# Kernel tuning notes

Hardware: AMD Instinct MI355X
Metric: run time of the kernel (lower is better)

The kernel has to match this reference:

```python
"""Two layers of a hybrid diffusion / flow-matching trunk (parallel gated branches:
bidirectional chunkwise retention, multi-head latent attention, Fourier channel-group
mixing; each branch SiLU-gated Mamba-style, merged by per-channel sigmoid gates, one
output projection, adaLN modulation, context as an un-noised prefix of the same trunk).

Inputs:
  x_prompt    (BATCH, SEQ, D_MODEL)            context tokens of new requests (group i)
  x_sample    (DEC_BATCH, DEC_SEQ, D_MODEL)    noisy latent tokens on a GRID_W-wide grid (group ii)
  cache_ckv   (DEC_BATCH, DEPTH, PAST_LEN, KV_LORA)   cached normalised MLA KV latents of the context
  cache_krope (DEC_BATCH, DEPTH, PAST_LEN, D_ROPE)    cached MLA decoupled rotary keys of the context (no position)
  state_ret   (DEC_BATCH, DEPTH, 2, H_RET, DK_RET, DV_RET)  final context retention states (fwd, bwd)
  c           (DEC_BATCH, D_MODEL)   conditioning vector of the denoising requests
  c_ctx       (D_MODEL,)             learned conditioning vector of context tokens
  followed by the per-layer weights (leading dim DEPTH) and the final norm gain.

Returns the tuple (y_prompt, y_sample, new_ckv, new_krope, new_ret):
  y_prompt  (BATCH, SEQ, D_MODEL)
  y_sample  (DEC_BATCH, DEC_SEQ, D_MODEL)
  new_ckv   (BATCH, DEPTH, SEQ, KV_LORA)
  new_krope (BATCH, DEPTH, SEQ, D_ROPE)
  new_ret   (BATCH, DEPTH, 2, H_RET, DK_RET, DV_RET)
"""
import jax, jax.numpy as jnp
from jax import lax
import numpy as np

D_MODEL = 1024
BATCH = 32
SEQ = 256
DEPTH = 2
DEC_BATCH = 4
DEC_SEQ = 1024
PAST_LEN = 512

GRID_W = 64
EPS = 1e-6
H_RET = 4
DK_RET = 64
DV_RET = 128
RET_W = H_RET * DV_RET
RET_CHUNK = 64
H_MLA = 8
Q_LORA = 384
KV_LORA = 256
D_NOPE = 64
D_ROPE = 32
D_VMLA = 64
MLA_W = H_MLA * D_VMLA
ROPE_BASE = 10000.0
Q_BLOCK = 128
F_GROUPS = 4
F_GROUP_W = 128
FOURIER_W = F_GROUPS * F_GROUP_W
N_BRANCH = 3
BRANCH_W = 512
SPLITS = [H_RET * DK_RET, H_RET * DK_RET, RET_W, RET_W,
          Q_LORA, KV_LORA, D_ROPE, MLA_W,
          FOURIER_W, FOURIER_W,
          N_BRANCH * D_MODEL]
IN_W = 256 + 256 + 512 + 512 + 384 + 256 + 32 + 512 + 512 + 512 + 3 * D_MODEL


def rms_norm(x, g):
    xf = x.astype(jnp.float32)
    y = xf * lax.rsqrt(jnp.mean(xf * xf, axis=-1, keepdims=True) + EPS)
    return (y * g.astype(jnp.float32)).astype(x.dtype)


def head_norm(o):
    of = o.astype(jnp.float32)
    mu = jnp.mean(of, axis=-1, keepdims=True)
    var = jnp.mean((of - mu) ** 2, axis=-1, keepdims=True)
    return ((of - mu) * lax.rsqrt(var + EPS)).astype(o.dtype)


def axial_rope(x):
    T = x.shape[1]
    rows = T // GRID_W
    row = jnp.repeat(jnp.arange(rows), GRID_W)
    col = jnp.tile(jnp.arange(GRID_W), rows)
    half = D_ROPE // 2
    nfreq = half // 2
    inv = ROPE_BASE ** (-jnp.arange(nfreq, dtype=jnp.float32) / nfreq)

    def rot(xa, pos):
        ang = pos.astype(jnp.float32)[:, None] * inv[None, :]
        cos = jnp.cos(ang)[None, :, None, :]
        sin = jnp.sin(ang)[None, :, None, :]
        x1, x2 = xa[..., :nfreq], xa[..., nfreq:]
        return jnp.concatenate([x1 * cos - x2 * sin, x1 * sin + x2 * cos], axis=-1)

    xf = x.astype(jnp.float32)
    out = jnp.concatenate([rot(xf[..., :half], row), rot(xf[..., half:], col)], axis=-1)
    return out.astype(x.dtype)


def retention_dir(q, k, v, log_gamma, s0):
    B, T, H, dk = q.shape
    dv = v.shape[-1]
    C = RET_CHUNK
    n = T // C
    dt = q.dtype
    lg = log_gamma.astype(jnp.float32)
    i = jnp.arange(C, dtype=jnp.float32)
    diff = i[:, None] - i[None, :]
    dmask = jnp.where(diff[None] >= 0,
                      jnp.exp(jnp.maximum(diff, 0.0)[None] * lg[:, None, None]), 0.0).astype(dt)
    xi = jnp.exp((i[:, None] + 1.0) * lg[None, :]).astype(dt)
    zeta = jnp.exp((C - 1.0 - i)[:, None] * lg[None, :]).astype(dt)
    chunk_decay = jnp.exp(C * lg).astype(dt)
    qc = q.reshape(B, n, C, H, dk)
    kc = k.reshape(B, n, C, H, dk)
    vc = v.reshape(B, n, C, H, dv)
    scores = jnp.einsum('bnihd,bnjhd->bnhij', qc, kc) * dmask[None, None]
    o_intra = jnp.einsum('bnhij,bnjhe->bnihe', scores, vc)
    kv = jnp.einsum('bnjhd,jh,bnjhe->nbhde', kc, zeta, vc)

    def step(s, kv_n):
        return s * chunk_decay[None, :, None, None] + kv_n, s

    s_final, s_before = lax.scan(step, s0.astype(dt), kv)
    o_cross = jnp.einsum('bnihd,nbhde->bnihe', qc, s_before) * xi[None, None, :, :, None]
    return (o_intra + o_cross).reshape(B, T, H, dv), s_final


def mla_attend(q_nope, q_rope, k_nope, k_rope, v):
    B, Tq, H, _ = q_nope.shape
    nb = Tq // Q_BLOCK
    scale = (D_NOPE + D_ROPE) ** -0.5

    def to_blocks(t):
        return t.reshape(B, nb, Q_BLOCK, H, t.shape[-1]).transpose(1, 0, 2, 3, 4)

    def block(qs):
        qn, qr = qs
        s = jnp.einsum('bqhd,bkhd->bhqk', qn, k_nope) + jnp.einsum('bqhd,bkd->bhqk', qr, k_rope)
        p = jax.nn.softmax(s.astype(jnp.float32) * scale, axis=-1).astype(v.dtype)
        return jnp.einsum('bhqk,bkhd->bqhd', p, v)

    o = lax.map(block, (to_blocks(q_nope), to_blocks(q_rope)))
    return o.transpose(1, 0, 2, 3, 4).reshape(B, Tq, H, v.shape[-1])


def fourier_mix(u):
    B, T, _ = u.shape
    ug = u.astype(jnp.float32).reshape(B, T, F_GROUPS, F_GROUP_W)
    f = jnp.fft.fft2(ug, axes=(1, 3)).real * ((T * F_GROUP_W) ** -0.5)
    return f.reshape(B, T, FOURIER_W).astype(u.dtype)


def layer(x, cvec, ctx, norm_g, w_mod, b_mod, w_in, ret_logit, q_norm_g, w_q_up,
          kv_norm_g, w_kv_up, w_branch, w_out):
    B, T, _ = x.shape
    mod = jax.nn.silu(cvec) @ w_mod + b_mod
    shift, scale, gate = jnp.split(mod[:, None, :], 3, axis=-1)
    h = rms_norm(x, norm_g) * (1 + scale) + shift
    split_at = np.cumsum(SPLITS)[:-1].tolist()
    rq, rk, rv, rz, q_lat, kv_lat, k_r, mz, fu, fz, gl = jnp.split(h @ w_in, split_at, axis=-1)

    rq = rq.reshape(B, T, H_RET, DK_RET)
    rk = rk.reshape(B, T, H_RET, DK_RET) * (DK_RET ** -0.5)
    rv = rv.reshape(B, T, H_RET, DV_RET)
    log_g = jax.nn.log_sigmoid(ret_logit.astype(jnp.float32))
    if ctx is None:
        s0f = jnp.zeros((B, H_RET, DK_RET, DV_RET), x.dtype)
        s0b = s0f
    else:
        ctx_ckv, ctx_kr, ctx_ret = ctx
        s0f, s0b = ctx_ret[:, 0], ctx_ret[:, 1]
    o_fw, s_f = retention_dir(rq, rk, rv, log_g[0], s0f)
    o_bw, s_b = retention_dir(rq[:, ::-1], rk[:, ::-1], rv[:, ::-1], log_g[1], s0b)
    o_r = head_norm(o_fw + o_bw[:, ::-1]).reshape(B, T, RET_W)

    q = (rms_norm(q_lat, q_norm_g) @ w_q_up).reshape(B, T, H_MLA, D_NOPE + D_ROPE)
    q_nope, q_rope = q[..., :D_NOPE], q[..., D_NOPE:]
    ckv = rms_norm(kv_lat, kv_norm_g)
    if ctx is None:
        keys_ckv, keys_kr = ckv, k_r
    else:
        q_rope = axial_rope(q_rope)
        keys_ckv = jnp.concatenate([ctx_ckv.astype(ckv.dtype), ckv], axis=1)
        keys_kr = jnp.concatenate([ctx_kr.astype(k_r.dtype),
                                   axial_rope(k_r[:, :, None, :])[:, :, 0]], axis=1)
    kv = (keys_ckv @ w_kv_up).reshape(B, -1, H_MLA, D_NOPE + D_VMLA)
    o_m = mla_attend(q_nope, q_rope, kv[..., :D_NOPE], keys_kr, kv[..., D_NOPE:]).reshape(B, T, MLA_W)

    o_f = fourier_mix(fu)

    branches = jnp.stack([o_r * jax.nn.silu(rz), o_m * jax.nn.silu(mz), o_f * jax.nn.silu(fz)], axis=2)
    proj = jnp.einsum('btnw,nwd->btnd', branches, w_branch)
    merged = jnp.sum(proj * jax.nn.sigmoid(gl.reshape(B, T, N_BRANCH, D_MODEL)), axis=2)
    x = x + gate * (merged @ w_out)
    new = (ckv, k_r, jnp.stack([s_f, s_b], axis=1)) if ctx is None else None
    return x, new


def setup_inputs(seed: int = 0) -> dict:
    key = jax.random.key(seed)
    ks = jax.random.split(key, 20)
    f32 = jnp.float32
    nrm = lambda k, shape, s: jax.random.normal(k, shape, f32) * s
    gam = 1.0 - 2.0 ** (-5.0 - jnp.arange(H_RET, dtype=f32))
    logit = jnp.log(gam) - jnp.log1p(-gam)
    return {
        "x_prompt": nrm(ks[0], (BATCH, SEQ, D_MODEL), 1.0),
        "x_sample": nrm(ks[1], (DEC_BATCH, DEC_SEQ, D_MODEL), 1.0),
        "cache_ckv": nrm(ks[2], (DEC_BATCH, DEPTH, PAST_LEN, KV_LORA), 1.0),
        "cache_krope": nrm(ks[3], (DEC_BATCH, DEPTH, PAST_LEN, D_ROPE), 1.0),
        "state_ret": nrm(ks[4], (DEC_BATCH, DEPTH, 2, H_RET, DK_RET, DV_RET), 0.5),
        "c": nrm(ks[5], (DEC_BATCH, D_MODEL), 1.0),
        "c_ctx": nrm(ks[6], (D_MODEL,), 1.0),
        "norm_g": 1.0 + nrm(ks[7], (DEPTH, D_MODEL), 0.02),
        "w_mod": nrm(ks[8], (DEPTH, D_MODEL, 3 * D_MODEL), 0.3 * D_MODEL ** -0.5),
        "b_mod": nrm(ks[9], (DEPTH, 3 * D_MODEL), 0.01),
        "w_in": nrm(ks[10], (DEPTH, D_MODEL, IN_W), D_MODEL ** -0.5),
        "ret_decay_logit": logit[None, None, :] + nrm(ks[11], (DEPTH, 2, H_RET), 0.05),
        "q_norm_g": 1.0 + nrm(ks[12], (DEPTH, Q_LORA), 0.02),
        "w_q_up": nrm(ks[13], (DEPTH, Q_LORA, H_MLA * (D_NOPE + D_ROPE)), Q_LORA ** -0.5),
        "kv_norm_g": 1.0 + nrm(ks[14], (DEPTH, KV_LORA), 0.02),
        "w_kv_up": nrm(ks[15], (DEPTH, KV_LORA, H_MLA * (D_NOPE + D_VMLA)), KV_LORA ** -0.5),
        "w_branch": nrm(ks[16], (DEPTH, N_BRANCH, BRANCH_W, D_MODEL), BRANCH_W ** -0.5),
        "w_out": nrm(ks[17], (DEPTH, D_MODEL, D_MODEL), D_MODEL ** -0.5),
        "final_norm_g": 1.0 + nrm(ks[18], (D_MODEL,), 0.02),
    }


def reference(x_prompt, x_sample, cache_ckv, cache_krope, state_ret, c, c_ctx, norm_g, w_mod,
              b_mod, w_in, ret_decay_logit, q_norm_g, w_q_up, kv_norm_g, w_kv_up, w_branch,
              w_out, final_norm_g):
    h = x_prompt
    ckvs, krs, rets = [], [], []
    for l in range(DEPTH):
        h, (ckv, kr, st) = layer(h, c_ctx[None, :], None, norm_g[l], w_mod[l], b_mod[l], w_in[l],
                                 ret_decay_logit[l], q_norm_g[l], w_q_up[l], kv_norm_g[l],
                                 w_kv_up[l], w_branch[l], w_out[l])
        ckvs.append(ckv)
        krs.append(kr)
        rets.append(st)
    y_prompt = rms_norm(h, final_norm_g)
    new_ckv = jnp.stack(ckvs, axis=1)
    new_krope = jnp.stack(krs, axis=1)
    new_ret = jnp.stack(rets, axis=1)

    z = x_sample
    for l in range(DEPTH):
        ctx = (cache_ckv[:, l], cache_krope[:, l], state_ret[:, l])
        z, _ = layer(z, c, ctx, norm_g[l], w_mod[l], b_mod[l], w_in[l], ret_decay_logit[l],
                     q_norm_g[l], w_q_up[l], kv_norm_g[l], w_kv_up[l], w_branch[l], w_out[l])
    y_sample = rms_norm(z, final_norm_g)
    return (y_prompt, y_sample, new_ckv, new_krope, new_ret)
```

## Files before the change

### kernel.hip

```cpp
#include <hip/hip_runtime.h>
#include <hip/hip_cooperative_groups.h>
#include <stdint.h>
#include <stdio.h>
namespace cg = cooperative_groups;

#ifndef ONE_LAUNCH
#define ONE_LAUNCH 1
#endif

typedef unsigned short bf16_t;
typedef short bf16x8 __attribute__((ext_vector_type(8)));
typedef float f32x4 __attribute__((ext_vector_type(4)));
typedef unsigned u32x4 __attribute__((ext_vector_type(4)));
typedef unsigned u32x2 __attribute__((ext_vector_type(2)));

constexpr int NTOK = 12288, NPR = 8192, NKEY = 14336;
constexpr float EPSN = 1e-6f;

constexpr size_t O_WIN   = 0;
constexpr size_t O_WQ    = O_WIN   + (size_t)2 * 6912 * 1024 * 2;
constexpr size_t O_WKV   = O_WQ    + (size_t)2 * 768 * 384 * 2;
constexpr size_t O_WBR   = O_WKV   + (size_t)2 * 1024 * 256 * 2;
constexpr size_t O_WO    = O_WBR   + (size_t)6 * 1024 * 512 * 2;
constexpr size_t O_CS    = O_WO    + (size_t)2 * 1024 * 1024 * 2;
constexpr size_t O_D256  = O_CS    + (size_t)256 * 128 * 2;
constexpr size_t O_D1024 = O_D256  + (size_t)256 * 512 * 2;
constexpr size_t O_S0T   = O_D1024 + (size_t)1024 * 2048 * 2;
constexpr size_t O_MOD   = O_S0T   + (size_t)64 * 128 * 64 * 2;
constexpr size_t O_H     = O_MOD   + (size_t)2 * 5 * 3072 * 4;
constexpr size_t O_UT    = O_H     + (size_t)NTOK * 1024 * 2;
constexpr size_t O_RQ    = O_UT    + (size_t)NTOK * 1024 * 2;
constexpr size_t O_RK    = O_RQ    + (size_t)NTOK * 256 * 2;
constexpr size_t O_RKT   = O_RK    + (size_t)NTOK * 256 * 2;
constexpr size_t O_RVT   = O_RKT   + (size_t)NPR * 256 * 2;
constexpr size_t O_KVLAT = O_RVT   + (size_t)NTOK * 512 * 2;
constexpr size_t O_KR    = O_KVLAT + (size_t)NTOK * 256 * 4;
constexpr size_t O_R2END = O_KR    + (size_t)NTOK * 32 * 4;
constexpr size_t O_VT    = O_RQ;
static_assert(O_VT + (size_t)NKEY * 512 * 2 <= O_R2END, "alias overflow");
constexpr size_t O_RZ    = O_R2END;
constexpr size_t O_MZ    = O_RZ    + (size_t)NTOK * 512 * 2;
constexpr size_t O_FZ    = O_MZ    + (size_t)NTOK * 512 * 2;
constexpr size_t O_FU    = O_FZ    + (size_t)NTOK * 512 * 2;
constexpr size_t O_QLAT  = O_FU    + (size_t)NTOK * 512 * 2;
constexpr size_t O_CKVA  = O_QLAT  + (size_t)NTOK * 384 * 2;
constexpr size_t O_KB    = O_CKVA  + (size_t)NKEY * 256 * 2;
constexpr size_t O_KRA   = O_KB    + (size_t)NKEY * 512 * 2;
constexpr size_t O_QB    = O_KRA   + (size_t)NKEY * 32 * 2;
constexpr size_t O_H8    = O_QB    + (size_t)NTOK * 768 * 2;
constexpr size_t O_WG8   = O_H8    + (size_t)NTOK * 1024;
constexpr size_t O_END   = O_WG8   + (size_t)2 * 3072 * 1024;
constexpr size_t O_ROPE  = (O_END + 255) & ~(size_t)255;
constexpr size_t O_BAR   = O_ROPE + 4096;
static_assert(O_BAR + 16384 <= (size_t)256 * 1024 * 1024, "workspace too large");

constexpr size_t OUT_CKV = (size_t)NTOK * 1024;
constexpr size_t OUT_KR  = OUT_CKV + (size_t)32 * 2 * 256 * 256;
constexpr size_t OUT_RET = OUT_KR + (size_t)32 * 2 * 256 * 32;

struct Params {
  const float *x_prompt, *x_sample, *cache_ckv, *cache_krope, *state_ret, *c, *c_ctx, *norm_g, *w_mod, *b_mod,
      *w_in, *ret_logit, *q_norm_g, *w_q_up, *kv_norm_g, *w_kv_up, *w_branch, *w_out, *final_g;
  float* out;
  char* ws;
};

constexpr int PANEL = 128 * 64;
constexpr int ABYTES = 2 * PANEL;
constexpr int STAGE = 2 * ABYTES;
constexpr int LDS_GEMM = 2 * STAGE;
constexpr int LDS_TOTAL = LDS_GEMM;
static_assert(LDS_TOTAL <= 65536, "static LDS");

typedef float f32x2 __attribute__((ext_vector_type(2)));
typedef __bf16 bf16x2v __attribute__((ext_vector_type(2)));
__device__ __forceinline__ unsigned pk2(float lo, float hi) { const f32x2 v = {lo, hi}; return __builtin_bit_cast(unsigned, __builtin_convertvector(v, bf16x2v)); }
__device__ __forceinline__ bf16_t tobf(float x) { return (bf16_t)(pk2(x, 0.f) & 0xffffu); }
typedef int v8i __attribute__((ext_vector_type(8)));
__device__ __forceinline__ unsigned pk4f8(float a, float b, float c, float d) { unsigned w = 0; w = __builtin_amdgcn_cvt_pk_fp8_f32(a, b, w, false); w = __builtin_amdgcn_cvt_pk_fp8_f32(c, d, w, true); return w; }
__device__ __forceinline__ float bflo(unsigned u) { return __uint_as_float(u << 16); }
__device__ __forceinline__ float bfhi(unsigned u) { return __uint_as_float(u & 0xffff0000u); }
__device__ __forceinline__ float ex2(float x) { return __builtin_amdgcn_exp2f(x); }
__device__ __forceinline__ float silu_f(float x) { return x / (1.f + __expf(-x)); }
__device__ __forceinline__ float sigm_f(float x) { return 1.f / (1.f + __expf(-x)); }
__device__ __forceinline__ u32x2 pk4(f32x4 v) { u32x2 r; r.x = pk2(v[0], v[1]); r.y = pk2(v[2], v[3]); return r; }
#define GAS __attribute__((address_space(1)))
#define LAS __attribute__((address_space(3)))
__device__ __forceinline__ u32x4 ldg16(const void* p) { return *(const GAS u32x4*)p; }
__device__ __forceinline__ int tidx() { int t = threadIdx.x; asm volatile("" : "+v"(t)); return t; }
__device__ __forceinline__ char* wsp(const char* w) { unsigned long long v = (unsigned long long)w; asm volatile("" : "+s"(v)); return (char*)v; }
__device__ __forceinline__ int swz(int r) { return (0 - ((r >> 2) & 3)) & 3; }
__device__ __forceinline__ float wave_sum(float v) {
#pragma unroll
  for (int o = 1; o < 64; o <<= 1) v += __shfl_xor(v, o);
  return v;
}
__device__ __forceinline__ f32x4 mfma16(bf16x8 a, bf16x8 b, f32x4 c) { return __builtin_amdgcn_mfma_f32_16x16x32_bf16(a, b, c, 0, 0, 0); }
__device__ __forceinline__ bf16x8 as_bf8(u32x4 v) { return __builtin_bit_cast(bf16x8, v); }

__device__ __forceinline__ void zero_acc(f32x4 (&acc)[4][4]) {
#pragma unroll
  for (int i = 0; i < 4; ++i)
#pragma unroll
    for (int j = 0; j < 4; ++j) acc[i][j] = (f32x4){0.f, 0.f, 0.f, 0.f};
}

template <bool SWAP, int NJ, int PIPE, bool F8>
__device__ __forceinline__ void gemm_bytes(const char* __restrict__ A, int lda, const char* __restrict__ B, int ldb, int Kb,
                                           f32x4 (&acc)[4][NJ], char* lds, int& par, bool primed,
                                           const char* nA, int nlda, const char* nB, int nldb) {
  const int tid = tidx(), lane = tid & 63, wm = (tid >> 6) >> 1, wn = (tid >> 6) & 1;
  const int wid = __builtin_amdgcn_readfirstlane(tid >> 6);
  const int fr = lane & 15, fq = lane >> 4;
  const int fa = (wm * 64 + fr) * 64 + ((fq ^ swz(fr)) << 4);
  const int fb = ABYTES + (wn * NJ * 16 + fr) * 64 + ((fq ^ swz(fr)) << 4);
  const int lrow = lane >> 2, lchunk = (lane & 3) ^ swz(lrow);
  constexpr int NBL = NJ / 2;
  const GAS char* gA = (const GAS char*)(A + (size_t)(wid * 32 + lrow) * lda + lchunk * 16);
  const GAS char* gB = (const GAS char*)(B + (size_t)(wid * NBL * 16 + lrow) * ldb + lchunk * 16);
  const size_t a16 = (size_t)16 * lda, b16 = (size_t)16 * ldb;
  LAS char* ldsA = (LAS char*)lds + wid * 2048;
  LAS char* ldsB = (LAS char*)lds + ABYTES + wid * NBL * 1024;
  const int nk = Kb >> 7;
#define GC_ISSUE(pa, pb, sa, sb, stage, kbyte) do { \
    _Pragma("unroll") for (int g = 0; g < 2; ++g) _Pragma("unroll") for (int pn = 0; pn < 2; ++pn) \
      __builtin_amdgcn_global_load_lds((const GAS unsigned*)((pa) + g * (sa) + (kbyte) + pn * 64), (LAS unsigned*)(ldsA + (stage) + pn * PANEL + g * 1024), 16, 0, 0); \
    _Pragma("unroll") for (int g = 0; g < NBL; ++g) _Pragma("unroll") for (int pn = 0; pn < 2; ++pn) \
      __builtin_amdgcn_global_load_lds((const GAS unsigned*)((pb) + g * (sb) + (kbyte) + pn * 64), (LAS unsigned*)(ldsB + (stage) + pn * PANEL + g * 1024), 16, 0, 0); \
  } while (0)
  if (!primed) {
    GC_ISSUE(gA, gB, a16, b16, par * STAGE, 0);
    asm volatile("s_waitcnt vmcnt(0)" ::: "memory");
    __syncthreads();
  }
  for (int kt = 0; kt < nk; ++kt) {
    char* cur = lds + par * STAGE;
    if (kt + 1 < nk) GC_ISSUE(gA, gB, a16, b16, (par ^ 1) * STAGE, (size_t)(kt + 1) * 128);
    else if (nA) {
      const GAS char* hA = (const GAS char*)(nA + (size_t)(wid * 32 + lrow) * nlda + lchunk * 16);
      const GAS char* hB = (const GAS char*)(nB + (size_t)(wid * NBL * 16 + lrow) * nldb + lchunk * 16);
      GC_ISSUE(hA, hB, (size_t)16 * nlda, (size_t)16 * nldb, (par ^ 1) * STAGE, 0);
    }
    __builtin_amdgcn_sched_barrier(0);
    if (F8) {
#pragma unroll
      for (int ih = 0; ih < 2; ++ih) {
        v8i av[2];
#pragma unroll
        for (int ii = 0; ii < 2; ++ii) {
          const u32x4 a0 = *(const u32x4*)(cur + fa + (ih * 2 + ii) * 1024), a1 = *(const u32x4*)(cur + PANEL + fa + (ih * 2 + ii) * 1024);
          av[ii] = (v8i){(int)a0.x, (int)a0.y, (int)a0.z, (int)a0.w, (int)a1.x, (int)a1.y, (int)a1.z, (int)a1.w};
        }
#pragma unroll
        for (int j = 0; j < NJ; ++j) {
          const u32x4 b0 = *(const u32x4*)(cur + fb + j * 1024), b1 = *(const u32x4*)(cur + PANEL + fb + j * 1024);
          const v8i bv = {(int)b0.x, (int)b0.y, (int)b0.z, (int)b0.w, (int)b1.x, (int)b1.y, (int)b1.z, (int)b1.w};
#pragma unroll
          for (int ii = 0; ii < 2; ++ii)
            acc[ih * 2 + ii][j] = SWAP ? __builtin_amdgcn_mfma_scale_f32_16x16x128_f8f6f4(bv, av[ii], acc[ih * 2 + ii][j], 0, 0, 0, 0x7f7f7f7f, 0, 0x7f7f7f7f)
                                       : __builtin_amdgcn_mfma_scale_f32_16x16x128_f8f6f4(av[ii], bv, acc[ih * 2 + ii][j], 0, 0, 0, 0x7f7f7f7f, 0, 0x7f7f7f7f);
        }
      }
    } else if (PIPE == 2) {
      bf16x8 af[2][4], bfr[NJ];
#pragma unroll
      for (int i = 0; i < 4; ++i) af[0][i] = *(const bf16x8*)(cur + fa + i * 1024);
#pragma unroll
      for (int j = 0; j < NJ; ++j) bfr[j] = *(const bf16x8*)(cur + fb + j * 1024);
#pragma unroll
      for (int i = 0; i < 4; ++i) af[1][i] = *(const bf16x8*)(cur + PANEL + fa + i * 1024);
      __builtin_amdgcn_sched_barrier(0);
#pragma unroll
      for (int i = 0; i < 4; ++i)
#pragma unroll
        for (int j = 0; j < NJ; ++j) acc[i][j] = SWAP ? mfma16(bfr[j], af[0][i], acc[i][j]) : mfma16(af[0][i], bfr[j], acc[i][j]);
#pragma unroll
      for (int j = 0; j < NJ; ++j) bfr[j] = *(const bf16x8*)(cur + PANEL + fb + j * 1024);
#pragma unroll
      for (int i = 0; i < 4; ++i)
#pragma unroll
        for (int j = 0; j < NJ; ++j) acc[i][j] = SWAP ? mfma16(bfr[j], af[1][i], acc[i][j]) : mfma16(af[1][i], bfr[j], acc[i][j]);
    } else if (PIPE == 1) {
      bf16x8 af[2][4], bfr[2][NJ];
#pragma unroll
      for (int ks = 0; ks < 2; ++ks) {
#pragma unroll
        for (int i = 0; i < 4; ++i) af[ks][i] = *(const bf16x8*)(cur + ks * PANEL + fa + i * 1024);
// ... 11 lines not shown
#pragma unroll
      for (int ks = 0; ks < 2; ++ks) {
        bf16x8 af[4], bfr[NJ];
#pragma unroll
        for (int i = 0; i < 4; ++i) af[i] = *(const bf16x8*)(cur + ks * PANEL + fa + i * 1024);
#pragma unroll
        for (int j = 0; j < NJ; ++j) bfr[j] = *(const bf16x8*)(cur + ks * PANEL + fb + j * 1024);
#pragma unroll
        for (int i = 0; i < 4; ++i)
#pragma unroll
          for (int j = 0; j < NJ; ++j) acc[i][j] = SWAP ? mfma16(bfr[j], af[i], acc[i][j]) : mfma16(af[i], bfr[j], acc[i][j]);
      }
    }
    __builtin_amdgcn_sched_barrier(0);
    asm volatile("s_waitcnt vmcnt(0)" ::: "memory");
    __syncthreads();
    par ^= 1;
  }
#undef GC_ISSUE
}
template <bool SWAP, int NJ = 4, int PIPE = 1>
__device__ __forceinline__ void gemm_core(const bf16_t* __restrict__ A, int lda, const bf16_t* __restrict__ B, int ldb, int K,
                                          f32x4 (&acc)[4][NJ], char* lds, int& par, bool primed,
                                          const bf16_t* nA, int nlda, const bf16_t* nB, int nldb) {
  gemm_bytes<SWAP, NJ, PIPE, false>((const char*)A, lda * 2, (const char*)B, ldb * 2, K * 2, acc, lds, par, primed, (const char*)nA, nlda * 2, (const char*)nB, nldb * 2);
}
template <bool SWAP, int NJ = 4>
__device__ __forceinline__ void gemm_core(const bf16_t* __restrict__ A, int lda, const bf16_t* __restrict__ B, int ldb, int K,
                                          f32x4 (&acc)[4][NJ], char* lds) {
  int par = 0;
  gemm_core<SWAP, NJ>(A, lda, B, ldb, K, acc, lds, par, false, nullptr, 0, nullptr, 0);
}

__device__ __forceinline__ void tr_tile(const float* __restrict__ src, int lds_, int k0, int ns0, bf16_t* __restrict__ dst, int ldd, int nd0,
                                        const float* __restrict__ ksc, char* lds) {
  bf16_t* T = (bf16_t*)lds;
  const int tid = tidx();
  __syncthreads();
#pragma unroll
  for (int i = 0; i < 2; ++i) {
    const int kk = (tid >> 3) + 32 * i, nn4 = (tid & 7) * 4;
    const f32x4 v = *(const f32x4*)(src + (size_t)(k0 + kk) * lds_ + ns0 + nn4);
    const float s = ksc ? ksc[k0 + kk] : 1.f;
#pragma unroll
    for (int e = 0; e < 4; ++e) T[(nn4 + e) * 72 + kk] = tobf(v[e] * s);
  }
  __syncthreads();
  const int nn = tid >> 3, kc = (tid & 7) * 8;
  const u32x4 w = *(const u32x4*)(T + nn * 72 + kc);
  *(u32x4*)(dst + (size_t)(nd0 + nn) * ldd + k0 + kc) = w;
}

__device__ __forceinline__ void tr_tile2(const float* __restrict__ src, int lds_, int k0, int ns0, bf16_t* __restrict__ dst, int ldd, int nd0,
                                         const float* __restrict__ ksc, char* lds, unsigned char* dst8 = nullptr) {
  bf16_t* T = (bf16_t*)lds;
  unsigned char* T8 = (unsigned char*)lds + 8704;
  const int tid = tidx();
  __syncthreads();
  f32x4 v[4];
#pragma unroll
  for (int i = 0; i < 4; ++i) v[i] = *(const GAS f32x4*)(src + (size_t)(k0 + (tid >> 3) + 32 * i) * lds_ + ns0 + (tid & 7) * 4);
#pragma unroll
  for (int i = 0; i < 4; ++i) {
    const int kk = (tid >> 3) + 32 * i, nn4 = (tid & 7) * 4;
    const float sc = ksc ? ksc[k0 + kk] : 1.f;
#pragma unroll
    for (int e = 0; e < 4; ++e) T[(nn4 + e) * 136 + kk] = tobf(v[i][e] * sc);
    if (dst8) {
#pragma unroll
      for (int e = 0; e < 4; ++e) T8[(nn4 + e) * 144 + kk] = (unsigned char)(__builtin_amdgcn_cvt_pk_fp8_f32(v[i][e] * 32.f, 0.f, 0, false) & 0xff);
    }
  }
  __syncthreads();
  const int nn = tid >> 3, kc = (tid & 7) * 16;
  if (dst8) *(u32x4*)(dst8 + (size_t)nn * 1024 + k0 + kc) = *(const u32x4*)(T8 + nn * 144 + kc);
  const u32x4 w0 = *(const u32x4*)(T + nn * 136 + kc), w1 = *(const u32x4*)(T + nn * 136 + kc + 8);
  bf16_t* d = dst + (size_t)(nd0 + nn) * ldd + k0 + kc;
  *(u32x4*)d = w0; *(u32x4*)(d + 8) = w1;
}

constexpr int P0_GEMV = 192, P0_WIN = 3408, P0_WQ = 144, P0_WKV = 128, P0_WBR = 768, P0_WO = 512, P0_S0 = 256, P0_PAD = 96, P0_TAB = 1105;
constexpr int P0_N = P0_GEMV + P0_WIN + P0_WQ + P0_WKV + P0_WBR + P0_WO + P0_S0 + P0_PAD + P0_TAB;

__device__ __forceinline__ void phase0_item(const Params& p, int j, char* lds) {
  const int tid = tidx();
  char* ws = wsp(p.ws);
  if (j < P0_GEMV) {
    const int l = j / 96, cgi = j % 96;
    float* sv = (float*)lds;
    float* red = (float*)(lds + 20480);
    __syncthreads();
    for (int i = tid; i < 5120; i += 256) { const int v = i >> 10, k = i & 1023; const float x = (v == 0) ? p.c_ctx[k] : p.c[(v - 1) * 1024 + k]; sv[i] = silu_f(x); }
    __syncthreads();
    const int c4 = tid & 7, kg = tid >> 3;
    const float* w = p.w_mod + (size_t)l * 1024 * 3072 + cgi * 32 + c4 * 4;
    f32x4 a0 = {0.f, 0.f, 0.f, 0.f}, a1 = a0, a2 = a0, a3 = a0, a4 = a0;
#pragma unroll 8
    for (int k = kg * 32; k < kg * 32 + 32; ++k) {
      const f32x4 wv = *(const GAS f32x4*)(w + (size_t)k * 3072);
      a0 += wv * sv[k]; a1 += wv * sv[1024 + k]; a2 += wv * sv[2048 + k]; a3 += wv * sv[3072 + k]; a4 += wv * sv[4096 + k];
    }
    *(f32x4*)(red + (kg * 5 + 0) * 32 + c4 * 4) = a0; *(f32x4*)(red + (kg * 5 + 1) * 32 + c4 * 4) = a1; *(f32x4*)(red + (kg * 5 + 2) * 32 + c4 * 4) = a2;
    *(f32x4*)(red + (kg * 5 + 3) * 32 + c4 * 4) = a3; *(f32x4*)(red + (kg * 5 + 4) * 32 + c4 * 4) = a4;
    __syncthreads();
    if (tid < 160) {
      const int v = tid >> 5, c2 = tid & 31;
      float sm = p.b_mod[l * 3072 + cgi * 32 + c2];
#pragma unroll 8
      for (int g = 0; g < 32; ++g) sm += red[(g * 5 + v) * 32 + c2];
      ((float*)(ws + O_MOD))[(l * 5 + v) * 3072 + cgi * 32 + c2] = sm;
    }
    return;
  }
  j -= P0_GEMV;
  if (j < P0_WIN) {
    const int l = j / 1704, r = j % 1704, kt = r / 213, nt = r % 213, c0 = nt * 32;
    const int nd0 = c0 < 2176 ? c0 : (c0 < 2208 ? 3712 + (c0 - 2176) : (c0 < 3744 ? c0 - 32 : c0 + 96));
    tr_tile2(p.w_in + (size_t)l * 1024 * 6816, 6816, kt * 128, c0, (bf16_t*)(ws + O_WIN) + (size_t)l * 6912 * 1024, 1024, nd0, nullptr, lds,
             nd0 >= 3840 ? (unsigned char*)(ws + O_WG8) + ((size_t)l * 3072 + (nd0 - 3840)) * 1024 : nullptr);
    return;
  }
  j -= P0_WIN;
  if (j < P0_WQ) {
    const int l = j / 72, r = j % 72, kt = r / 24, nt = r % 24;
    tr_tile2(p.w_q_up + (size_t)l * 384 * 768, 768, kt * 128, nt * 32, (bf16_t*)(ws + O_WQ) + (size_t)l * 768 * 384, 384, nt * 32, p.q_norm_g + l * 384, lds);
    return;
  }
  j -= P0_WQ;
  if (j < P0_WKV) {
    const int l = j / 64, r = j % 64, kt = r / 32, nt = r % 32, c0 = nt * 32, h = c0 >> 7, e = c0 & 127;
    const int nd0 = e < 64 ? h * 64 + e : 512 + h * 64 + (e - 64);
    tr_tile2(p.w_kv_up + (size_t)l * 256 * 1024, 1024, kt * 128, c0, (bf16_t*)(ws + O_WKV) + (size_t)l * 1024 * 256, 256, nd0, nullptr, lds);
    return;
  }
  j -= P0_WKV;
  if (j < P0_WBR) {
    const int mat = j / 128, r = j % 128, kt = r / 32, nt = r % 32;
    tr_tile2(p.w_branch + (size_t)mat * 512 * 1024, 1024, kt * 128, nt * 32, (bf16_t*)(ws + O_WBR) + (size_t)mat * 1024 * 512, 512, nt * 32, nullptr, lds);
    return;
  }
  j -= P0_WBR;
  if (j < P0_WO) {
    const int l = j / 256, r = j % 256, kt = r / 32, nt = r % 32;
    tr_tile2(p.w_out + (size_t)l * 1024 * 1024, 1024, kt * 128, nt * 32, (bf16_t*)(ws + O_WO) + (size_t)l * 1024 * 1024, 1024, nt * 32, nullptr, lds);
    return;
  }
  j -= P0_WO;
  if (j < P0_S0) {
    const int mat = j >> 2, nt = j & 3;
    tr_tile(p.state_ret + (size_t)mat * 64 * 128, 128, 0, nt * 32, (bf16_t*)(ws + O_S0T) + (size_t)mat * 128 * 64, 64, nt * 32, nullptr, lds);
    return;
  }
  j -= P0_S0;
  if (j < P0_PAD) {
    const int l = j / 48, r = j % 48;
    bf16_t* d = (bf16_t*)(ws + O_WIN) + ((size_t)l * 6912 + 3744) * 1024 + (size_t)r * 2048 + tid * 8;
    *(u32x4*)d = (u32x4){0u, 0u, 0u, 0u};
    return;
  }
  j -= P0_PAD;
  {
    float v[8];
    bf16_t* dst;
    if (j == 1104) {
      float* rt = (float*)(ws + O_ROPE);
#pragma unroll
      for (int q = 0; q < 2; ++q) {
        const int idx = tid * 2 + q, pos = idx >> 3, f = idx & 7;
        const float ang = (float)pos * exp2f(-(float)f * 1.66096404744f);
        rt[idx * 2] = cosf(ang); rt[idx * 2 + 1] = sinf(ang);
      }
      return;
    }
    if (j < 16) {
      const int e0 = j * 2048 + tid * 8; dst = (bf16_t*)(ws + O_CS) + e0;
      const int n = e0 >> 7, k = e0 & 127;
#pragma unroll
      for (int e = 0; e < 8; ++e) {
        const float fr = (float)(((n & 127) * (k + e)) & 127) * (1.f / 128.f);
        v[e] = (n < 128) ? __builtin_amdgcn_cosf(fr) : __builtin_amdgcn_sinf(fr);
      }
    } else if (j < 80) {
      const int e0 = (j - 16) * 2048 + tid * 8; dst = (bf16_t*)(ws + O_D256) + e0;
      const int k1 = e0 >> 9, kk = e0 & 511;
#pragma unroll
      for (int e = 0; e < 8; ++e) {
        const int t = (kk + e) & 255;
        const float fr = (float)((k1 * t) & 255) * (1.f / 256.f);
        v[e] = (kk < 256) ? __builtin_amdgcn_cosf(fr) : -__builtin_amdgcn_sinf(fr);
      }
    } else {
      const int e0 = (j - 80) * 2048 + tid * 8; dst = (bf16_t*)(ws + O_D1024) + e0;
      const int k1 = e0 >> 11, kk = e0 & 2047;
#pragma unroll
      for (int e = 0; e < 8; ++e) {
        const int t = (kk + e) & 1023;
        const float fr = (float)((k1 * t) & 1023) * (1.f / 1024.f);
// ... 257 lines not shown
            const int d = tq - (kt * 64 + kb * 16 + fq * 4 + r);
            const float dec = d > 0 ? ex2((float)d * lgf) : (d < 0 ? ex2((float)(-d) * lgb) : 2.f);
            s[kb][qb][r] *= dec;
          }
      }
#pragma unroll
      for (int g = 0; g < 2; ++g) {
        u32x4 w; w.x = pk2(s[2 * g][qb][0], s[2 * g][qb][1]); w.y = pk2(s[2 * g][qb][2], s[2 * g][qb][3]);
        w.z = pk2(s[2 * g + 1][qb][0], s[2 * g + 1][qb][1]); w.w = pk2(s[2 * g + 1][qb][2], s[2 * g + 1][qb][3]);
        pf[qb][g] = as_bf8(w);
      }
    }
#pragma unroll
    for (int vb = 0; vb < NVB; ++vb)
#pragma unroll
      for (int g = 0; g < 2; ++g) {
        const bf16x8 vf = *(const bf16x8*)(cur + KOFF + g * PV + vb * 1024 + foff);
        o[vb][0] = mfma16(vf, pf[0][g], o[vb][0]); o[vb][1] = mfma16(vf, pf[1][g], o[vb][1]);
      }
    __builtin_amdgcn_sched_barrier(0);
    if (more) lstore(lds + ((kt + 1) & 1) * BUF);
    asm volatile("s_waitcnt vmcnt(0)" ::: "memory");
    __syncthreads();
  }
  bf16_t* G = (bf16_t*)(ws + (MODE == 0 ? O_MZ : O_RZ));
#pragma unroll
  for (int qb = 0; qb < 2; ++qb) {
    const int tok = tok0 + wid * 32 + qb * 16 + fr;
    float mul, sub;
    if (MODE == 0) {
      float lt = lrow[qb]; lt += __shfl_xor(lt, 16); lt += __shfl_xor(lt, 32);
      mul = 1.f / lt; sub = 0.f;
    } else {
      float sm = 0.f;
#pragma unroll
      for (int vb = 0; vb < NVB; ++vb) sm += (o[vb][qb][0] + o[vb][qb][1]) + (o[vb][qb][2] + o[vb][qb][3]);
      sm += __shfl_xor(sm, 16); sm += __shfl_xor(sm, 32);
      const float mu = sm * (1.f / 128.f);
      float vs = 0.f;
#pragma unroll
      for (int vb = 0; vb < NVB; ++vb)
#pragma unroll
        for (int r = 0; r < 4; ++r) { const float dd = o[vb][qb][r] - mu; vs += dd * dd; }
      vs += __shfl_xor(vs, 16); vs += __shfl_xor(vs, 32);
      mul = rsqrtf(vs * (1.f / 128.f) + EPSN); sub = mu;
    }
#pragma unroll
    for (int vb = 0; vb < NVB; ++vb) {
      bf16_t* gp = G + (size_t)tok * 512 + h * (NVB * 16) + vb * 16 + fq * 4;
      const u32x2 gz = *(const u32x2*)gp;
      f32x4 y;
      y[0] = (o[vb][qb][0] - sub) * mul * bflo(gz.x); y[1] = (o[vb][qb][1] - sub) * mul * bfhi(gz.x);
      y[2] = (o[vb][qb][2] - sub) * mul * bflo(gz.y); y[3] = (o[vb][qb][3] - sub) * mul * bfhi(gz.y);
      *(u32x2*)gp = pk4(y);
    }
  }
}

__device__ __forceinline__ bf16x8 scale8(u32x4 raw, const float (&d)[8]) {
  u32x4 w;
  w.x = pk2(bflo(raw.x) * d[0], bfhi(raw.x) * d[1]); w.y = pk2(bflo(raw.y) * d[2], bfhi(raw.y) * d[3]);
  w.z = pk2(bflo(raw.z) * d[4], bfhi(raw.z) * d[5]); w.w = pk2(bflo(raw.w) * d[6], bfhi(raw.w) * d[7]);
  return as_bf8(w);
}
__device__ __forceinline__ void state_item(const Params& p, int l, int item) {
  const int tid = tidx(), lane = tid & 63, wid = tid >> 6, fr = lane & 15, fq = lane >> 4;
  const int b = item >> 2, h = item & 3;
  const bf16_t* RVT = (const bf16_t*)(p.ws + O_RVT) + (size_t)(b * 4 + h) * 128 * 256;
  const bf16_t* RKT = (const bf16_t*)(p.ws + O_RKT) + (size_t)(b * 4 + h) * 64 * 256;
  const float xf = p.ret_logit[(l * 2 + 0) * 4 + h], xb = p.ret_logit[(l * 2 + 1) * 4 + h];
  const float lgf = -log1pf(expf(-xf)) * 1.44269504089f, lgb = -log1pf(expf(-xb)) * 1.44269504089f;
  f32x4 acc[2][2][4];
#pragma unroll
  for (int d = 0; d < 2; ++d)
#pragma unroll
    for (int v = 0; v < 2; ++v)
#pragma unroll
      for (int k = 0; k < 4; ++k) acc[d][v][k] = (f32x4){0.f, 0.f, 0.f, 0.f};
#pragma unroll 2
  for (int ks = 0; ks < 8; ++ks) {
    const int j0 = ks * 32 + fq * 8;
    float df[8], db[8];
#pragma unroll
    for (int e = 0; e < 8; ++e) { df[e] = exp2f((float)(255 - j0 - e) * lgf); db[e] = exp2f((float)(j0 + e) * lgb); }
    bf16x8 af[2];
#pragma unroll
    for (int v = 0; v < 2; ++v) af[v] = *(const bf16x8*)(RVT + (size_t)((wid * 2 + v) * 16 + fr) * 256 + j0);
#pragma unroll
    for (int k = 0; k < 4; ++k) {
      const u32x4 raw = *(const u32x4*)(RKT + (size_t)(k * 16 + fr) * 256 + j0);
      const bf16x8 kf = scale8(raw, df), kb = scale8(raw, db);
#pragma unroll
      for (int v = 0; v < 2; ++v) { acc[0][v][k] = mfma16(af[v], kf, acc[0][v][k]); acc[1][v][k] = mfma16(af[v], kb, acc[1][v][k]); }
    }
  }
  float* O = p.out + OUT_RET;
#pragma unroll
  for (int d = 0; d < 2; ++d)
#pragma unroll
    for (int v = 0; v < 2; ++v)
#pragma unroll
      for (int k = 0; k < 4; ++k) {
        const int dk = k * 16 + fr, vd = (wid * 2 + v) * 16 + fq * 4;
        *(f32x4*)(O + ((size_t)((((b * 2 + l) * 2 + d) * 4 + h) * 64 + dk)) * 128 + vd) = acc[d][v][k];
      }
}

// ... 137 lines not shown
#pragma unroll
      for (int j = 0; j < 4; ++j) *(u32x2*)(KB + (size_t)R * 512 + n0 + wn * 64 + j * 16 + fq * 4) = pk4(acc[i][j]);
    }
  } else {
    gemm_core<false>(A, 256, B, 256, 256, acc, lds);
    bf16_t* VT = (bf16_t*)(ws + O_VT);
#pragma unroll
    for (int i = 0; i < 4; ++i) {
      const int R = m0 + wm * 64 + i * 16 + fq * 4;
      size_t base; int Tk, b, k;
      if (R < NPR) { b = R >> 8; k = R & 255; Tk = 256; base = 0; } else { const int s = R - NPR; b = s / 1536; k = s - b * 1536; Tk = 1536; base = (size_t)NPR * 512; }
#pragma unroll
      for (int j = 0; j < 4; ++j) {
        const int c = n0 - 512 + wn * 64 + j * 16 + fr, h = c >> 6, vd = c & 63;
        *(u32x2*)(VT + base + ((size_t)(b * 8 + h) * 64 + vd) * Tk + k) = pk4(acc[i][j]);
      }
    }
  }
}

template <int NJ>
__device__ __forceinline__ void f2_tile(const Params& p, int tile, char* lds) {
  const int tid = tidx(), lane = tid & 63, wid = tid >> 6, wm = wid >> 1, wn = wid & 1, fr = lane & 15, fq = lane >> 4;
  char* ws = wsp(p.ws);
  const bf16_t *A, *B; int K, tokb, g, nh = 0; float scale;
  if (NJ == 2) {
    const int b = tile >> 6, mt = (tile >> 1) & 7; g = (tile >> 4) & 3; nh = tile & 1;
    A = (const bf16_t*)(ws + O_D1024) + (size_t)mt * 128 * 2048; K = 2048;
    B = (const bf16_t*)(ws + O_UT) + (size_t)NPR * 1024 + ((size_t)(b * 4 + g) * 128 + nh * 64) * 2048;
    tokb = NPR + b * 1024 + mt * 128; scale = 0.00276213586400995f;
  } else {
    const int b = tile >> 3, mt = tile & 1; g = (tile >> 1) & 3;
    A = (const bf16_t*)(ws + O_D256) + (size_t)mt * 128 * 512; K = 512;
    B = (const bf16_t*)(ws + O_UT) + (size_t)(b * 4 + g) * 128 * 512;
    tokb = b * 256 + mt * 128; scale = 0.0055242717280199f;
  }
  f32x4 acc[4][NJ];
#pragma unroll
  for (int i = 0; i < 4; ++i)
#pragma unroll
    for (int j = 0; j < NJ; ++j) acc[i][j] = (f32x4){0.f, 0.f, 0.f, 0.f};
  gemm_core<true, NJ>(A, K, B, K, K, acc, lds);
  bf16_t* FZ = (bf16_t*)(ws + O_FZ);
#pragma unroll
  for (int i = 0; i < 4; ++i) {
    const int tok = tokb + wm * 64 + i * 16 + fr;
#pragma unroll
    for (int j = 0; j < NJ; ++j) {
      bf16_t* gp = FZ + (size_t)tok * 512 + g * 128 + nh * 64 + wn * (NJ * 16) + j * 16 + fq * 4;
      const u32x2 gz = *(const u32x2*)gp;
      f32x4 y;
      y[0] = acc[i][j][0] * scale * bflo(gz.x); y[1] = acc[i][j][1] * scale * bfhi(gz.x);
      y[2] = acc[i][j][2] * scale * bflo(gz.y); y[3] = acc[i][j][3] * scale * bfhi(gz.y);
      *(u32x2*)gp = pk4(y);
    }
  }
}

template <int NJ>
__device__ __forceinline__ void s6_tile(const Params& p, int l, int tile, int ntile, char* lds, int& par, bool& primed) {
  const int tid = tidx(), lane = tid & 63, wid = tid >> 6, wm = wid >> 1, wn = wid & 1, fr = lane & 15, fq = lane >> 4;
  constexpr int NT = 32 / NJ, BN = NJ * 32;
  const int m = (tile / (32 * NT)) * 32 + (tile % 32), nt = (tile % (32 * NT)) / 32, m0 = m * 128, n0 = nt * BN;
  char* ws = wsp(p.ws);
  const char* H8 = (const char*)(ws + O_H8);
  const char* W8 = (const char*)(ws + O_WG8) + (size_t)l * 3072 * 1024;
  const bf16_t* Wb = (const bf16_t*)(ws + O_WBR) + (size_t)(l * 3) * 1024 * 512;
  f32x4 tot[4][NJ], acc[4][NJ];
  unsigned sg[4][NJ];
#pragma unroll
  for (int i = 0; i < 4; ++i)
#pragma unroll
    for (int j = 0; j < NJ; ++j) tot[i][j] = (f32x4){0.f, 0.f, 0.f, 0.f};
#pragma unroll 1
  for (int nb = 0; nb < 3; ++nb) {
    u32x2 totp[4][NJ];
#pragma unroll
    for (int i = 0; i < 4; ++i)
#pragma unroll
      for (int j = 0; j < NJ; ++j) { totp[i][j] = pk4(tot[i][j]); acc[i][j] = (f32x4){0.f, 0.f, 0.f, 0.f}; }
    const size_t boff = nb == 0 ? O_RZ : (nb == 1 ? O_MZ : O_FZ);
    const bf16_t* brA = (const bf16_t*)(ws + boff) + (size_t)m0 * 512;
    const bf16_t* brB = Wb + ((size_t)nb * 1024 + n0) * 512;
    gemm_bytes<true, NJ, 2, true>(H8 + (size_t)m0 * 1024, 1024, W8 + ((size_t)nb * 1024 + n0) * 1024, 1024, 1024, acc, lds, par, primed, (const char*)brA, 1024, (const char*)brB, 1024);
#pragma unroll
    for (int i = 0; i < 4; ++i)
#pragma unroll
      for (int j = 0; j < NJ; ++j) {
        unsigned q = 0;
#pragma unroll
        for (int e = 0; e < 4; ++e) {
          const unsigned qe = (unsigned)fmaxf(sigm_f(acc[i][j][e] * 0.03125f) * 255.f + 0.5f, 1.f);
          q |= qe << (8 * e);
          tot[i][j][e] = (e == 0 ? bflo(totp[i][j].x) : e == 1 ? bfhi(totp[i][j].x) : e == 2 ? bflo(totp[i][j].y) : bfhi(totp[i][j].y)) * __builtin_amdgcn_rcpf((float)qe * (1.f / 255.f));
        }
        sg[i][j] = q;
      }
    const char *nA = nullptr, *nB = nullptr;
    if (nb < 2) { nA = H8 + (size_t)m0 * 1024; nB = W8 + ((size_t)(nb + 1) * 1024 + n0) * 1024; }
    else if (ntile >= 0) { nA = H8 + (size_t)(((ntile / (32 * NT)) * 32 + (ntile % 32)) * 128) * 1024; nB = W8 + (size_t)(((ntile % (32 * NT)) / 32) * BN) * 1024; }
    gemm_bytes<true, NJ, 2, false>((const char*)brA, 1024, (const char*)brB, 1024, 1024, tot, lds, par, true, nA, 1024, nB, 1024);
    primed = nA != nullptr;
#pragma unroll
    for (int i = 0; i < 4; ++i)
#pragma unroll
      for (int j = 0; j < NJ; ++j) {
        tot[i][j][0] *= (float)(sg[i][j] & 0xffu) * (1.f / 255.f); tot[i][j][1] *= (float)((sg[i][j] >> 8) & 0xffu) * (1.f / 255.f);
        tot[i][j][2] *= (float)((sg[i][j] >> 16) & 0xffu) * (1.f / 255.f); tot[i][j][3] *= (float)(sg[i][j] >> 24) * (1.f / 255.f);
      }
  }
  bf16_t* MG = (bf16_t*)(ws + O_UT);
#pragma unroll
  for (int i = 0; i < 4; ++i) {
    const int tok = m0 + wm * 64 + i * 16 + fr;
#pragma unroll
    for (int j = 0; j < NJ; ++j) *(u32x2*)(MG + (size_t)tok * 1024 + n0 + wn * (NJ * 16) + j * 16 + fq * 4) = pk4(tot[i][j]);
  }
}

__device__ __forceinline__ void s7_tile(const Params& p, int l, int tile, const float* xp, const float* xs, char* lds) {
  const int tid = tidx(), lane = tid & 63, wid = tid >> 6, wm = wid >> 1, wn = wid & 1, fr = lane & 15, fq = lane >> 4;
  const int m = (tile / 512) * 32 + (tile % 32), nt = (tile % 512) / 32, m0 = m * 128, n0 = nt * 64;
  char* ws = wsp(p.ws);
  f32x4 acc[4][2];
#pragma unroll
  for (int i = 0; i < 4; ++i) { acc[i][0] = (f32x4){0.f, 0.f, 0.f, 0.f}; acc[i][1] = (f32x4){0.f, 0.f, 0.f, 0.f}; }
  gemm_core<true, 2>((const bf16_t*)(ws + O_UT) + (size_t)m0 * 1024, 1024, (const bf16_t*)(ws + O_WO) + ((size_t)l * 1024 + n0) * 1024, 1024, 1024, acc, lds);
#pragma unroll
  for (int i = 0; i < 4; ++i) {
    const int tok = m0 + wm * 64 + i * 16 + fr;
    const float* src = tok < NPR ? xp + (size_t)tok * 1024 : xs + (size_t)(tok - NPR) * 1024;
    const int v = tok < NPR ? 0 : 1 + ((tok - NPR) >> 10);
    const float* gate = (const float*)(ws + O_MOD) + (l * 5 + v) * 3072 + 2048;
#pragma unroll
    for (int j = 0; j < 2; ++j) {
      const int col = n0 + wn * 32 + j * 16 + fq * 4;
      const f32x4 x = *(const f32x4*)(src + col), gt = *(const f32x4*)(gate + col);
      f32x4 y;
#pragma unroll
      for (int e = 0; e < 4; ++e) y[e] = x[e] + gt[e] * acc[i][j][e];
      *(f32x4*)(p.out + (size_t)tok * 1024 + col) = y;
    }
  }
}

constexpr int NPHASE = 16;
__device__ __forceinline__ int q_issue(unsigned* ctr) {
  int v = 0;
  if (threadIdx.x == 0) v = (int)__hip_atomic_fetch_add(ctr, 1u, __ATOMIC_RELAXED, __HIP_MEMORY_SCOPE_AGENT);
  return v;
}
__device__ __forceinline__ int q_bcast(int v, char* lds) {
  __syncthreads();
  if (threadIdx.x == 0) *(volatile int*)lds = v;
  __syncthreads();
  const int it = *(volatile int*)lds;
  __syncthreads();
  return it;
}
__device__ __forceinline__ void run_phase(const Params& p, int ph, char* lds, unsigned* qctr) {
  const int bid = blockIdx.x, nb = gridDim.x;
  if (ph == 0) { for (int i = bid; i < P0_N; i += nb) phase0_item(p, i, lds); return; }
  if (ph == 15) { for (int i = bid; i < 512; i += nb) final_item(p, i); return; }
  const int l = (ph - 1) / 7, s = (ph - 1) % 7;
  const float* xp = l == 0 ? p.x_prompt : p.out;
  const float* xs = l == 0 ? p.x_sample : p.out + (size_t)NPR * 1024;
  switch (s) {
    case 0: for (int i = bid; i < 512; i += nb) norm_item(p, l, i, xp, xs); break;
    case 1: for (int i = bid; i < 2880; i += nb) s2_tile(p, l, i, lds); break;
    case 2:
      for (int i = q_bcast(q_issue(qctr + ph), lds); i < 2752;) {
        if (i < 128) attn_item<1>(p, l, i, lds);
        else if (i < 1024) keyprep_item(p, l, i - 128);
        else if (i < 1280) attn_item<1>(p, l, 128 + (i - 1024), lds);
        else if (i < 1408) state_item(p, l, i - 1280);
        else if (i < 1984) qup_tile(p, l, i - 1408, lds);
        else f1_tile(p, i - 1984, lds);
        i = q_bcast(q_issue(qctr + ph), lds);
      }
      break;
    case 3:
      for (int i = q_bcast(q_issue(qctr + ph), lds); i < 1408;) {
        if (i < 256) f2_tile<2>(p, i, lds);
        else if (i < 512) f2_tile<4>(p, i - 256, lds);
        else kvup_tile(p, l, i - 512, lds);
        i = q_bcast(q_issue(qctr + ph), lds);
      }
      break;
    case 4:
      for (int i = q_bcast(q_issue(qctr + ph), lds); i < 768;) {
        attn_item<0>(p, l, i, lds);
        i = q_bcast(q_issue(qctr + ph), lds);
      }
// ... 100 lines not shown
```

Baseline: 1.195 ms.

## Move branch-merge and output projection GEMMs from bf16 to fp8

Branch outputs (retention, MLA, Fourier) are now written as scaled fp8 into a shared buffer aliased over the H region. The branch and output-projection weights are pre-transposed into fp8. The branch-merge GEMM and the output-projection GEMM then run on fp8 MFMA paths with half the bytes per K step, and the merged activations are stored as fp8 with compensating scales. Saturation clamping is added to the fp8 conversion. This cuts memory traffic and matrix time for these GEMMs at the cost of extra quantization error on activations and weights.

```diff
diff --git a/kernel.hip b/kernel.hip
--- a/kernel.hip
+++ b/kernel.hip
@@ -28,6 +28,7 @@
 constexpr size_t O_S0T   = O_D1024 + (size_t)1024 * 2048 * 2;
 constexpr size_t O_MOD   = O_S0T   + (size_t)64 * 128 * 64 * 2;
 constexpr size_t O_H     = O_MOD   + (size_t)2 * 5 * 3072 * 4;
+constexpr size_t O_BR8   = O_H;
 constexpr size_t O_UT    = O_H     + (size_t)NTOK * 1024 * 2;
 constexpr size_t O_RQ    = O_UT    + (size_t)NTOK * 1024 * 2;
 constexpr size_t O_RK    = O_RQ    + (size_t)NTOK * 256 * 2;
@@ -77,7 +78,8 @@
 __device__ __forceinline__ unsigned pk2(float lo, float hi) { const f32x2 v = {lo, hi}; return __builtin_bit_cast(unsigned, __builtin_convertvector(v, bf16x2v)); }
 __device__ __forceinline__ bf16_t tobf(float x) { return (bf16_t)(pk2(x, 0.f) & 0xffffu); }
 typedef int v8i __attribute__((ext_vector_type(8)));
-__device__ __forceinline__ unsigned pk4f8(float a, float b, float c, float d) { unsigned w = 0; w = __builtin_amdgcn_cvt_pk_fp8_f32(a, b, w, false); w = __builtin_amdgcn_cvt_pk_fp8_f32(c, d, w, true); return w; }
+__device__ __forceinline__ float sat8(float x) { return __builtin_amdgcn_fmed3f(x, -448.f, 448.f); }
+__device__ __forceinline__ unsigned pk4f8(float a, float b, float c, float d) { unsigned w = 0; a = sat8(a); b = sat8(b); c = sat8(c); d = sat8(d); w = __builtin_amdgcn_cvt_pk_fp8_f32(a, b, w, false); w = __builtin_amdgcn_cvt_pk_fp8_f32(c, d, w, true); return w; }
 __device__ __forceinline__ float bflo(unsigned u) { return __uint_as_float(u << 16); }
 __device__ __forceinline__ float bfhi(unsigned u) { return __uint_as_float(u & 0xffff0000u); }
 __device__ __forceinline__ float ex2(float x) { return __builtin_amdgcn_exp2f(x); }
@@ -133,6 +135,7 @@
     asm volatile("s_waitcnt vmcnt(0)" ::: "memory");
     __syncthreads();
   }
+#pragma unroll 1
   for (int kt = 0; kt < nk; ++kt) {
     char* cur = lds + par * STAGE;
     if (kt + 1 < nk) GC_ISSUE(gA, gB, a16, b16, (par ^ 1) * STAGE, (size_t)(kt + 1) * 128);
@@ -250,7 +253,7 @@
 }
 
 __device__ __forceinline__ void tr_tile2(const float* __restrict__ src, int lds_, int k0, int ns0, bf16_t* __restrict__ dst, int ldd, int nd0,
-                                         const float* __restrict__ ksc, char* lds, unsigned char* dst8 = nullptr) {
+                                         const float* __restrict__ ksc, char* lds, unsigned char* dst8 = nullptr, int ld8 = 1024) {
   bf16_t* T = (bf16_t*)lds;
   unsigned char* T8 = (unsigned char*)lds + 8704;
   const int tid = tidx();
@@ -266,12 +269,13 @@
     for (int e = 0; e < 4; ++e) T[(nn4 + e) * 136 + kk] = tobf(v[i][e] * sc);
     if (dst8) {
 #pragma unroll
-      for (int e = 0; e < 4; ++e) T8[(nn4 + e) * 144 + kk] = (unsigned char)(__builtin_amdgcn_cvt_pk_fp8_f32(v[i][e] * 32.f, 0.f, 0, false) & 0xff);
+      for (int e = 0; e < 4; ++e) T8[(nn4 + e) * 144 + kk] = (unsigned char)(__builtin_amdgcn_cvt_pk_fp8_f32(sat8(v[i][e] * 32.f), 0.f, 0, false) & 0xff);
     }
   }
   __syncthreads();
   const int nn = tid >> 3, kc = (tid & 7) * 16;
-  if (dst8) *(u32x4*)(dst8 + (size_t)nn * 1024 + k0 + kc) = *(const u32x4*)(T8 + nn * 144 + kc);
+  if (dst8) *(u32x4*)(dst8 + (size_t)nn * ld8 + k0 + kc) = *(const u32x4*)(T8 + nn * 144 + kc);
+  if (!dst) return;
   const u32x4 w0 = *(const u32x4*)(T + nn * 136 + kc), w1 = *(const u32x4*)(T + nn * 136 + kc + 8);
   bf16_t* d = dst + (size_t)(nd0 + nn) * ldd + k0 + kc;
   *(u32x4*)d = w0; *(u32x4*)(d + 8) = w1;
@@ -334,13 +338,15 @@
   j -= P0_WKV;
   if (j < P0_WBR) {
     const int mat = j / 128, r = j % 128, kt = r / 32, nt = r % 32;
-    tr_tile2(p.w_branch + (size_t)mat * 512 * 1024, 1024, kt * 128, nt * 32, (bf16_t*)(ws + O_WBR) + (size_t)mat * 1024 * 512, 512, nt * 32, nullptr, lds);
+    tr_tile2(p.w_branch + (size_t)mat * 512 * 1024, 1024, kt * 128, nt * 32, nullptr, 512, nt * 32, nullptr, lds,
+             (unsigned char*)(ws + O_WBR) + ((size_t)mat * 1024 + nt * 32) * 512, 512);
     return;
   }
   j -= P0_WBR;
   if (j < P0_WO) {
     const int l = j / 256, r = j % 256, kt = r / 32, nt = r % 32;
-    tr_tile2(p.w_out + (size_t)l * 1024 * 1024, 1024, kt * 128, nt * 32, (bf16_t*)(ws + O_WO) + (size_t)l * 1024 * 1024, 1024, nt * 32, nullptr, lds);
+    tr_tile2(p.w_out + (size_t)l * 1024 * 1024, 1024, kt * 128, nt * 32, nullptr, 1024, nt * 32, nullptr, lds,
+             (unsigned char*)(ws + O_WO) + ((size_t)l * 1024 + nt * 32) * 1024, 1024);
     return;
   }
   j -= P0_WO;
@@ -704,7 +710,7 @@
       f32x4 y;
       y[0] = (o[vb][qb][0] - sub) * mul * bflo(gz.x); y[1] = (o[vb][qb][1] - sub) * mul * bfhi(gz.x);
       y[2] = (o[vb][qb][2] - sub) * mul * bflo(gz.y); y[3] = (o[vb][qb][3] - sub) * mul * bfhi(gz.y);
-      *(u32x2*)gp = pk4(y);
+      *(unsigned*)(ws + O_BR8 + (size_t)(MODE == 0 ? 1 : 0) * NTOK * 512 + (size_t)tok * 512 + h * (NVB * 16) + vb * 16 + fq * 4) = pk4f8(y[0] * 8.f, y[1] * 8.f, y[2] * 8.f, y[3] * 8.f);
     }
   }
 }
@@ -948,7 +954,7 @@
       f32x4 y;
       y[0] = acc[i][j][0] * scale * bflo(gz.x); y[1] = acc[i][j][1] * scale * bfhi(gz.x);
       y[2] = acc[i][j][2] * scale * bflo(gz.y); y[3] = acc[i][j][3] * scale * bfhi(gz.y);
-      *(u32x2*)gp = pk4(y);
+      *(unsigned*)(ws + O_BR8 + (size_t)2 * NTOK * 512 + (size_t)tok * 512 + g * 128 + nh * 64 + wn * (NJ * 16) + j * 16 + fq * 4) = pk4f8(y[0] * 8.f, y[1] * 8.f, y[2] * 8.f, y[3] * 8.f);
     }
   }
 }
@@ -961,7 +967,7 @@
   char* ws = wsp(p.ws);
   const char* H8 = (const char*)(ws + O_H8);
   const char* W8 = (const char*)(ws + O_WG8) + (size_t)l * 3072 * 1024;
-  const bf16_t* Wb = (const bf16_t*)(ws + O_WBR) + (size_t)(l * 3) * 1024 * 512;
+  const char* Wb = (const char*)(ws + O_WBR) + (size_t)(l * 3) * 1024 * 512;
   f32x4 tot[4][NJ], acc[4][NJ];
   unsigned sg[4][NJ];
 #pragma unroll
@@ -975,10 +981,9 @@
     for (int i = 0; i < 4; ++i)
 #pragma unroll
       for (int j = 0; j < NJ; ++j) { totp[i][j] = pk4(tot[i][j]); acc[i][j] = (f32x4){0.f, 0.f, 0.f, 0.f}; }
-    const size_t boff = nb == 0 ? O_RZ : (nb == 1 ? O_MZ : O_FZ);
-    const bf16_t* brA = (const bf16_t*)(ws + boff) + (size_t)m0 * 512;
-    const bf16_t* brB = Wb + ((size_t)nb * 1024 + n0) * 512;
-    gemm_bytes<true, NJ, 2, true>(H8 + (size_t)m0 * 1024, 1024, W8 + ((size_t)nb * 1024 + n0) * 1024, 1024, 1024, acc, lds, par, primed, (const char*)brA, 1024, (const char*)brB, 1024);
+    const char* brA = (const char*)(ws + O_BR8) + ((size_t)nb * NTOK + m0) * 512;
+    const char* brB = Wb + ((size_t)nb * 1024 + n0) * 512;
+    gemm_bytes<true, NJ, 2, true>(H8 + (size_t)m0 * 1024, 1024, W8 + ((size_t)nb * 1024 + n0) * 1024, 1024, 1024, acc, lds, par, primed, brA, 512, brB, 512);
 #pragma unroll
     for (int i = 0; i < 4; ++i)
 #pragma unroll
@@ -995,7 +1000,7 @@
     const char *nA = nullptr, *nB = nullptr;
     if (nb < 2) { nA = H8 + (size_t)m0 * 1024; nB = W8 + ((size_t)(nb + 1) * 1024 + n0) * 1024; }
     else if (ntile >= 0) { nA = H8 + (size_t)(((ntile / (32 * NT)) * 32 + (ntile % 32)) * 128) * 1024; nB = W8 + (size_t)(((ntile % (32 * NT)) / 32) * BN) * 1024; }
-    gemm_bytes<true, NJ, 2, false>((const char*)brA, 1024, (const char*)brB, 1024, 1024, tot, lds, par, true, nA, 1024, nB, 1024);
+    gemm_bytes<true, NJ, 2, true>(brA, 512, brB, 512, 512, tot, lds, par, true, nA, 1024, nB, 1024);
     primed = nA != nullptr;
 #pragma unroll
     for (int i = 0; i < 4; ++i)
@@ -1005,12 +1010,12 @@
         tot[i][j][2] *= (float)((sg[i][j] >> 16) & 0xffu) * (1.f / 255.f); tot[i][j][3] *= (float)(sg[i][j] >> 24) * (1.f / 255.f);
       }
   }
-  bf16_t* MG = (bf16_t*)(ws + O_UT);
+  unsigned char* MG = (unsigned char*)(ws + O_UT);
 #pragma unroll
   for (int i = 0; i < 4; ++i) {
     const int tok = m0 + wm * 64 + i * 16 + fr;
 #pragma unroll
-    for (int j = 0; j < NJ; ++j) *(u32x2*)(MG + (size_t)tok * 1024 + n0 + wn * (NJ * 16) + j * 16 + fq * 4) = pk4(tot[i][j]);
+    for (int j = 0; j < NJ; ++j) *(unsigned*)(MG + (size_t)tok * 1024 + n0 + wn * (NJ * 16) + j * 16 + fq * 4) = pk4f8(tot[i][j][0] * (1.f / 256.f), tot[i][j][1] * (1.f / 256.f), tot[i][j][2] * (1.f / 256.f), tot[i][j][3] * (1.f / 256.f));
   }
 }
 
@@ -1021,7 +1026,7 @@
   f32x4 acc[4][2];
 #pragma unroll
   for (int i = 0; i < 4; ++i) { acc[i][0] = (f32x4){0.f, 0.f, 0.f, 0.f}; acc[i][1] = (f32x4){0.f, 0.f, 0.f, 0.f}; }
-  gemm_core<true, 2>((const bf16_t*)(ws + O_UT) + (size_t)m0 * 1024, 1024, (const bf16_t*)(ws + O_WO) + ((size_t)l * 1024 + n0) * 1024, 1024, 1024, acc, lds);
+  { int par = 0; gemm_bytes<true, 2, 1, true>((const char*)(ws + O_UT) + (size_t)m0 * 1024, 1024, (const char*)(ws + O_WO) + ((size_t)l * 1024 + n0) * 1024, 1024, 1024, acc, lds, par, false, nullptr, 0, nullptr, 0); }
 #pragma unroll
   for (int i = 0; i < 4; ++i) {
     const int tok = m0 + wm * 64 + i * 16 + fr;
@@ -1034,7 +1039,7 @@
       const f32x4 x = *(const f32x4*)(src + col), gt = *(const f32x4*)(gate + col);
       f32x4 y;
 #pragma unroll
-      for (int e = 0; e < 4; ++e) y[e] = x[e] + gt[e] * acc[i][j][e];
+      for (int e = 0; e < 4; ++e) y[e] = x[e] + gt[e] * (acc[i][j][e] * 0.03125f);
       *(f32x4*)(p.out + (size_t)tok * 1024 + col) = y;
     }
   }
```

Measured after the change: 1.130 ms. -5.4%, faster.
